# Kernel optimization log

Hardware: AMD Instinct MI355X
Metric: run time of the kernel (lower is better)

The kernel has to match this reference:

```python
"""Hybrid decoder layer (Hymba-style parallel head groups) over all positions at once.

Each layer:
  u = RMSNorm(h)
  one combined input projection of u -> columns partitioned into
    mLSTM group (4 heads): q, k (short causal conv + SiLU), v, output gate o, input gate i, forget gate f
    dilated sliding-window attention group (8 heads): q, k, v (QK-norm + rotary)
  mLSTM: chunkwise-parallel matrix memory with exponential input gate, sigmoid forget gate, max stabiliser
  attention: every head evaluates the three causal dilated patterns (128,1),(512,4),(2048,16);
             the three outputs are combined per position weighted by their softmax denominators
  concat(mLSTM heads, attention heads) -> one output projection -> residual
  u2 = RMSNorm(h); SwiGLU FFN -> residual

Inputs: x (BATCH, SEQ, D_MODEL) float32 plus per-layer parameters stacked over DEPTH.
Output: (BATCH, SEQ, D_MODEL).
"""
import jax
import jax.numpy as jnp
from jax import lax
import numpy as np

D_MODEL = 2048
BATCH = 2
SEQ = 4096
DEPTH = 1

M_HEADS = 4
A_HEADS = 8
M_V_DIM = D_MODEL // 2 // M_HEADS
M_QK_DIM = M_V_DIM // 2
A_HEAD_DIM = D_MODEL // 2 // A_HEADS
M_CHUNK = 64
CONV_WIDTH = 4
GATE_CAP = 15.0
ATTN_PATTERNS = ((128, 1), (512, 4), (2048, 16))
ROPE_THETA = 10000.0
NORM_EPS = 1e-6
D_FF = ((8 * D_MODEL + 3 * 256 - 1) // (3 * 256)) * 256
M_QK_WIDTH = M_HEADS * M_QK_DIM
M_V_WIDTH = M_HEADS * M_V_DIM
A_WIDTH = A_HEADS * A_HEAD_DIM
MIX_WIDTH = M_V_WIDTH + A_WIDTH
SPLIT_SIZES = (M_QK_WIDTH, M_QK_WIDTH, M_V_WIDTH, M_V_WIDTH, M_HEADS, M_HEADS, A_WIDTH, A_WIDTH, A_WIDTH)
IN_WIDTH = 2 * M_QK_WIDTH + 2 * M_V_WIDTH + 2 * M_HEADS + 3 * A_WIDTH


def rms_norm(x, w):
    xf = x.astype(jnp.float32)
    y = xf * lax.rsqrt(jnp.mean(xf * xf, axis=-1, keepdims=True) + NORM_EPS)
    return y * w.astype(jnp.float32)


def to_heads(t, n_heads):
    b, s, _ = t.shape
    return t.reshape(b, s, n_heads, -1).transpose(0, 2, 1, 3)


def from_heads(t):
    b, h, s, d = t.shape
    return t.transpose(0, 2, 1, 3).reshape(b, s, h * d)


def soft_cap(z):
    return GATE_CAP * jnp.tanh(z / GATE_CAP)


def causal_short_conv(x, w, b):
    k_width = w.shape[0]
    s = x.shape[1]
    xp = jnp.pad(x, ((0, 0), (k_width - 1, 0), (0, 0)))
    y = b
    for j in range(k_width):
        y = y + w[j] * xp[:, j:j + s]
    return y


def rope_tables(s, dim):
    inv_freq = ROPE_THETA ** (-jnp.arange(0, dim, 2, dtype=jnp.float32) / dim)
    ang = jnp.arange(s, dtype=jnp.float32)[:, None] * inv_freq[None, :]
    return jnp.cos(ang), jnp.sin(ang)


def apply_rope(x, cos, sin):
    half = x.shape[-1] // 2
    x1, x2 = x[..., :half], x[..., half:]
    return jnp.concatenate([x1 * cos - x2 * sin, x2 * cos + x1 * sin], axis=-1)


def mlstm_chunkwise(q, k, v, i_pre, f_pre):
    """q,k (B,H,S,Dk), v (B,H,S,Dv), i_pre/f_pre (B,H,S) -> h (B,H,S,Dv), all float32."""
    b, h, s, dk = q.shape
    dv = v.shape[-1]
    L = M_CHUNK
    nc = s // L
    q = q.reshape(b, h, nc, L, dk) * (dk ** -0.5)
    k = k.reshape(b, h, nc, L, dk)
    v = v.reshape(b, h, nc, L, dv)
    log_i = i_pre.reshape(b, h, nc, L)
    log_f = jax.nn.log_sigmoid(f_pre).reshape(b, h, nc, L)
    cum_f = jnp.cumsum(log_f, axis=-1)
    g = cum_f[..., -1]
    a = g[..., None] - cum_f + log_i
    m_loc = jnp.max(a, axis=-1)
    w_state = jnp.exp(a - m_loc[..., None])
    kv_c = jnp.einsum('bhcl,bhcld,bhcle->bhcde', w_state, k, v)
    n_c = jnp.einsum('bhcl,bhcld->bhcd', w_state, k)

    def step(carry, inp):
        c_st, n_st, m_st = carry
        kv, nn, ml, gg = inp
        m_new = jnp.maximum(gg + m_st, ml)
        s_old = jnp.exp(gg + m_st - m_new)
        s_new = jnp.exp(ml - m_new)
        c_new = s_old[..., None, None] * c_st + s_new[..., None, None] * kv
        n_new = s_old[..., None] * n_st + s_new[..., None] * nn
        return (c_new, n_new, m_new), (c_st, n_st, m_st)

    init = (jnp.zeros((b, h, dk, dv), jnp.float32), jnp.zeros((b, h, dk), jnp.float32),
            jnp.zeros((b, h), jnp.float32))
    xs = (jnp.moveaxis(kv_c, 2, 0), jnp.moveaxis(n_c, 2, 0), jnp.moveaxis(m_loc, 2, 0), jnp.moveaxis(g, 2, 0))
    _, (c_prev, n_prev, m_prev) = lax.scan(step, init, xs)
    c_prev = jnp.moveaxis(c_prev, 0, 2)
    n_prev = jnp.moveaxis(n_prev, 0, 2)
    m_prev = jnp.moveaxis(m_prev, 0, 2)

    causal = jnp.tril(jnp.ones((L, L), dtype=bool))
    d_log = cum_f[..., :, None] - cum_f[..., None, :] + log_i[..., None, :]
    d_log = jnp.where(causal, d_log, -jnp.inf)
    inter_log = cum_f + m_prev[..., None]
    m_t = jnp.maximum(inter_log, jnp.max(d_log, axis=-1))
    p_intra = jnp.exp(d_log - m_t[..., None])
    w_inter = jnp.exp(inter_log - m_t)
    s_qk = jnp.einsum('bhctd,bhcsd->bhcts', q, k) * p_intra
    num = (w_inter[..., None] * jnp.einsum('bhctd,bhcde->bhcte', q, c_prev)
           + jnp.einsum('bhcts,bhcse->bhcte', s_qk, v))
    den = w_inter * jnp.einsum('bhctd,bhcd->bhct', q, n_prev) + jnp.sum(s_qk, axis=-1)
    out = num / jnp.maximum(jnp.abs(den), jnp.exp(-m_t))[..., None]
    return out.reshape(b, h, s, dv)


def dilated_window_attention(q, k, v, window, dilation):
    """Causal: query t attends to t, t-d, ..., t-window. q,k,v (B,H,S,Dh) float32.
    Returns output (B,H,S,Dh) and log softmax denominator (B,H,S)."""
    b, h, s, dh = q.shape
    w_sub = window // dilation
    L = s // dilation
    nb = -(-L // w_sub)
    lp = nb * w_sub

    def to_sub(t):
        t = t.reshape(b, h, L, dilation, dh).transpose(0, 1, 3, 2, 4)
        return jnp.pad(t, ((0, 0), (0, 0), (0, 0), (0, lp - L), (0, 0)))

    def band(t):
        t = jnp.pad(t, ((0, 0), (0, 0), (0, 0), (w_sub, 0), (0, 0))).reshape(b, h, dilation, nb + 1, w_sub, dh)
        return jnp.concatenate([t[:, :, :, :-1], t[:, :, :, 1:]], axis=4)

    qb = to_sub(q).reshape(b, h, dilation, nb, w_sub, dh)
    kb = band(to_sub(k))
    vb = band(to_sub(v))
    scores = jnp.einsum('bhrnqd,bhrnkd->bhrnqk', qb, kb) * (dh ** -0.5)
    qi = jnp.arange(w_sub)[:, None]
    kj = jnp.arange(2 * w_sub)[None, :]
    blk = jnp.arange(nb)[:, None, None]
    dist = qi + w_sub - kj
    valid = (dist >= 0) & (dist <= w_sub) & (blk * w_sub + kj - w_sub >= 0)
    scores = jnp.where(valid, scores, -jnp.inf)
    m = jnp.max(scores, axis=-1, keepdims=True)
    p = jnp.exp(scores - m)
    den = jnp.sum(p, axis=-1)
    o = jnp.einsum('bhrnqk,bhrnkd->bhrnqd', p, vb) / den[..., None]
    lse = m[..., 0] + jnp.log(den)
    o = o.reshape(b, h, dilation, lp, dh)[:, :, :, :L].transpose(0, 1, 3, 2, 4).reshape(b, h, s, dh)
    lse = lse.reshape(b, h, dilation, lp)[:, :, :, :L].transpose(0, 1, 3, 2).reshape(b, h, s)
    return o, lse


def setup_inputs(seed: int = 0) -> dict:
    key = jax.random.key(seed)
    ks = jax.random.split(key, 20)
    f32 = jnp.float32

    def nrm(k, shape, scale):
        return jax.random.normal(k, shape, f32) * scale

    return {
        "x": nrm(ks[0], (BATCH, SEQ, D_MODEL), 1.0),
        "norm1_w": 1.0 + nrm(ks[1], (DEPTH, D_MODEL), 0.02),
        "w_in": nrm(ks[2], (DEPTH, D_MODEL, IN_WIDTH), D_MODEL ** -0.5),
        "conv_w": nrm(ks[3], (DEPTH, CONV_WIDTH, 2 * M_QK_WIDTH), CONV_WIDTH ** -0.5),
        "conv_b": nrm(ks[4], (DEPTH, 2 * M_QK_WIDTH), 0.01),
        "igate_b": nrm(ks[5], (DEPTH, M_HEADS), 0.1),
        "fgate_b": jnp.linspace(3.0, 6.0, M_HEADS, dtype=f32) + nrm(ks[6], (DEPTH, M_HEADS), 0.1),
        "q_norm_w": 1.0 + nrm(ks[7], (DEPTH, A_HEAD_DIM), 0.02),
        "k_norm_w": 1.0 + nrm(ks[8], (DEPTH, A_HEAD_DIM), 0.02),
        "mlstm_norm_w": 1.0 + nrm(ks[9], (DEPTH, M_HEADS, M_V_DIM), 0.02),
        "attn_norm_w": 1.0 + nrm(ks[10], (DEPTH, A_HEADS, A_HEAD_DIM), 0.02),
        "w_out": nrm(ks[11], (DEPTH, MIX_WIDTH, D_MODEL), MIX_WIDTH ** -0.5),
        "norm2_w": 1.0 + nrm(ks[12], (DEPTH, D_MODEL), 0.02),
        "w_gate": nrm(ks[13], (DEPTH, D_MODEL, D_FF), D_MODEL ** -0.5),
        "w_up": nrm(ks[14], (DEPTH, D_MODEL, D_FF), D_MODEL ** -0.5),
        "w_down": nrm(ks[15], (DEPTH, D_FF, D_MODEL), D_FF ** -0.5),
    }


def reference(x, norm1_w, w_in, conv_w, conv_b, igate_b, fgate_b, q_norm_w, k_norm_w,
              mlstm_norm_w, attn_norm_w, w_out, norm2_w, w_gate, w_up, w_down):
    dtype = x.dtype
    s = x.shape[1]
    cos, sin = rope_tables(s, A_HEAD_DIM)
    split_points = np.cumsum(SPLIT_SIZES)[:-1].tolist()
    h = x
    for l in range(DEPTH):
        u = rms_norm(h, norm1_w[l]).astype(dtype)
        proj = jnp.matmul(u, w_in[l]).astype(jnp.float32)
        mq, mk, mv, mo, mi, mf, aq, ak, av = jnp.split(proj, split_points, axis=-1)

        qk = jax.nn.silu(causal_short_conv(jnp.concatenate([mq, mk], axis=-1),
                                           conv_w[l].astype(jnp.float32), conv_b[l].astype(jnp.float32)))
        mq, mk = qk[..., :M_QK_WIDTH], qk[..., M_QK_WIDTH:]
        i_pre = soft_cap(mi + igate_b[l].astype(jnp.float32)).transpose(0, 2, 1)
        f_pre = soft_cap(mf + fgate_b[l].astype(jnp.float32)).transpose(0, 2, 1)
        hm = mlstm_chunkwise(to_heads(mq, M_HEADS), to_heads(mk, M_HEADS), to_heads(mv, M_HEADS), i_pre, f_pre)
        hm = rms_norm(hm, mlstm_norm_w[l][:, None, :])
        hm = from_heads(hm) * jax.nn.sigmoid(mo)

        qa = apply_rope(rms_norm(to_heads(aq, A_HEADS), q_norm_w[l]), cos, sin)
        ka = apply_rope(rms_norm(to_heads(ak, A_HEADS), k_norm_w[l]), cos, sin)
        va = to_heads(av, A_HEADS)
        outs = []
        lses = []
        for window, dilation in ATTN_PATTERNS:
            o_p, lse_p = dilated_window_attention(qa, ka, va, window, dilation)
            outs.append(o_p)
            lses.append(lse_p)
        alpha = jax.nn.softmax(jnp.stack(lses, axis=0), axis=0)
        ha = jnp.einsum('pbhs,pbhsd->bhsd', alpha, jnp.stack(outs, axis=0))
        ha = from_heads(rms_norm(ha, attn_norm_w[l][:, None, :]))

        mix = jnp.concatenate([hm, ha], axis=-1).astype(dtype)
        h = h + jnp.matmul(mix, w_out[l])

        u2 = rms_norm(h, norm2_w[l]).astype(dtype)
        ff = jax.nn.silu(jnp.matmul(u2, w_gate[l])) * jnp.matmul(u2, w_up[l])
        h = h + jnp.matmul(ff, w_down[l])
    return h.astype(dtype)
```

## Files before the change

kernel.hip:

```cpp
#include <hip/hip_runtime.h>
#include <cstdio>
#include <cstdint>

#define LAS __attribute__((address_space(3)))
#define GAS __attribute__((address_space(1)))
typedef unsigned short bf16;
typedef short bf16x8 __attribute__((ext_vector_type(8)));
typedef short s16x4 __attribute__((ext_vector_type(4)));
typedef float f32x4 __attribute__((ext_vector_type(4)));
typedef float f32x2 __attribute__((ext_vector_type(2)));
typedef unsigned u32x4 __attribute__((ext_vector_type(4)));
typedef unsigned u32x2 __attribute__((ext_vector_type(2)));
typedef __bf16 bf16x2_t __attribute__((ext_vector_type(2)));

constexpr int BATCH = 2, SEQ = 4096, DM = 2048, MTOK = BATCH * SEQ;
constexpr int INW = 6152, NPROJ = 6144, DFF = 5632, NGU = 2 * DFF;
constexpr int PC_MQ = 0, PC_MK = 512, PC_MO = 1024, PC_MV = 2048, PC_AQ = 3072, PC_AK = 4096, PC_AV = 5120;
constexpr float NORM_EPS = 1e-6f;
constexpr int NWAVES = 8;

constexpr size_t MiB = 1u << 20;
constexpr size_t WS_CTL = 0, CTL_ZERO_BYTES = 32 * 1024;
constexpr size_t WS_GLI = 1 * MiB;
constexpr size_t WS_GLF = WS_GLI + 128 * 1024;
// ... 236 lines not shown
    if constexpr (!ALIGN_EPI) { if (wr == 0) PG8_BAR; }
    PG8_BAR;
#undef PG8_SA
#undef PG8_SB
#undef PG8_STAGE
#undef PG8_LDA
#undef PG8_LDB
#undef PG8_MMA
#undef PG8_WAIT_V
#undef PG8_WAIT_L
#undef PG8_BAR
#undef PG8_SCHED
}
}

#define XB_TMO      128
#define XB_XCNT(j)  (256  + 64 * (j))
#define XB_XSUB(j)  (1280 + 64 * (j))
#define XB_XGEN(j)  (2304 + 64 * (j))
#define XB_TOP      3328
#define XB_TOPGEN   3392
#define XCD_BAR_WORDS 3456
#define XB_SPIN_CAP (1u << 18)
__device__ __forceinline__ unsigned xb_ld(unsigned* p)              { return __hip_atomic_load(p, __ATOMIC_RELAXED, __HIP_MEMORY_SCOPE_AGENT); }
__device__ __forceinline__ unsigned xb_add(unsigned* p, unsigned v) { return __hip_atomic_fetch_add(p, v, __ATOMIC_RELAXED, __HIP_MEMORY_SCOPE_AGENT); }
__device__ __forceinline__ unsigned xb_xcc_id() { return (unsigned)__builtin_amdgcn_s_getreg((3 << 11) | 20) & 0xFu; }
#define XB_SPIN(cond, bar) do { unsigned _sp = 0; while (cond) { __builtin_amdgcn_s_sleep(1); \
    if ((++_sp & 255u) == 0u) { if (xb_ld(&(bar)[XB_TMO])) break; if (_sp > XB_SPIN_CAP) { atomicAdd(&(bar)[XB_TMO], 1u); break; } } } } while (0)
struct XcdBarrier { unsigned* bar; unsigned x; volatile LAS unsigned* st; };
__device__ __forceinline__ XcdBarrier xcd_barrier_post(unsigned* bar, volatile LAS unsigned* st) {
    XcdBarrier b; b.bar = bar; b.x = xb_xcc_id(); b.st = st;
    if (threadIdx.x == 0) (void)xb_add(&bar[XB_XCNT(b.x)], 1u);
    return b;
}
__device__ __forceinline__ void xcd_barrier_complete(unsigned* bar, unsigned x, unsigned& nloc, unsigned& nx) {
    const unsigned G = gridDim.x * gridDim.y * gridDim.z;
    unsigned sum, cnt, mine, sp = 0u;
    for (;;) {
        sum = 0u; cnt = 0u; mine = 0u;
#pragma unroll
        for (unsigned j = 0; j < 16; ++j) { const unsigned c = xb_ld(&bar[XB_XCNT(j)]); sum += c; cnt += (c > 0u) ? 1u : 0u; mine = (j == x) ? c : mine; }
        if (sum == G) break;
        __builtin_amdgcn_s_sleep(1);
        if ((++sp & 255u) == 0u) { if (xb_ld(&bar[XB_TMO])) break; if (sp > XB_SPIN_CAP) { atomicAdd(&bar[XB_TMO], 1u); break; } }
    }
    nloc = mine > 0u ? mine : 1u; nx = cnt > 0u ? cnt : 1u;
}
__device__ __forceinline__ void xcd_barrier(const XcdBarrier& b) {
    asm volatile("s_waitcnt vmcnt(0)" ::: "memory");
    __syncthreads();
    if (threadIdx.x == 0) {
        unsigned* bar = b.bar;
        __builtin_amdgcn_s_waitcnt(0);
        unsigned nloc = b.st[0], nx = b.st[1];
        if (nloc == 0u) { xcd_barrier_complete(bar, b.x, nloc, nx); b.st[0] = nloc; b.st[1] = nx; }
        const unsigned old = xb_add(&bar[XB_XSUB(b.x)], 1u);
        const unsigned gen = old / nloc;
        if (old + 1u == (gen + 1u) * nloc) {
            __builtin_amdgcn_fence(__ATOMIC_RELEASE, "agent");
            asm volatile("s_waitcnt vmcnt(0)" ::: "memory");
            const unsigned og = xb_add(&bar[XB_TOP], 1u);
            const unsigned tg = og / nx;
            if (og + 1u == (tg + 1u) * nx) xb_add(&bar[XB_TOPGEN], 1u);
            else XB_SPIN(xb_ld(&bar[XB_TOPGEN]) == tg, bar);
            __builtin_amdgcn_fence(__ATOMIC_ACQUIRE, "agent");
            xb_add(&bar[XB_XGEN(b.x)], 1u);
            asm volatile("s_waitcnt vmcnt(0)" ::: "memory");
        } else {
            XB_SPIN(xb_ld(&bar[XB_XGEN(b.x)]) == gen, bar);
            __builtin_amdgcn_fence(__ATOMIC_ACQUIRE, "agent");
            asm volatile("s_waitcnt vmcnt(0)" ::: "memory");
        }
    }
    __syncthreads();
}

struct Args {
    const float* x; const float* norm1_w; const float* w_in; const float* conv_w; const float* conv_b; const float* igate_b; const float* fgate_b;
    const float* q_norm_w; const float* k_norm_w; const float* mlstm_norm_w; const float* attn_norm_w; const float* w_out; const float* norm2_w;
    const float* w_gate; const float* w_up; const float* w_down;
    float* out; unsigned char* ws; int dry; int pad;
};

struct TItem { const float* W; bf16* WT; const float* kscale; int ldw, K, nsrc0, ndst0, k0; };
__device__ __forceinline__ void titem_load(const TItem& t, f32x4 (&v)[8], int lane) {
    const float* src = t.W + (size_t)(t.k0 + (lane >> 3)) * t.ldw + t.nsrc0 + (lane & 7) * 4;
#pragma unroll
    for (int i = 0; i < 8; ++i) v[i] = __builtin_nontemporal_load((const f32x4*)(src + (size_t)(8 * i) * t.ldw));
}
__device__ __forceinline__ void titem_finish(const TItem& t, const f32x4 (&v)[8], LAS float* scr, int lane) {
#pragma unroll
    for (int i = 0; i < 8; ++i) { const int kk = 8 * i + (lane >> 3); const float sc = t.kscale ? t.kscale[t.k0 + kk] : 1.0f; LAS float* d = scr + kk * 33 + (lane & 7) * 4;
        d[0] = v[i][0] * sc; d[1] = v[i][1] * sc; d[2] = v[i][2] * sc; d[3] = v[i][3] * sc; }
    LDS_WAIT(); asm volatile("" ::: "memory");
    const int c = lane & 7;
#pragma unroll
    for (int j = 0; j < 4; ++j) { const int n = (lane >> 3) + 8 * j; const LAS float* s = scr + (8 * c) * 33 + n;
        u32x4 o; o.x = cvtpk(s[0 * 33], s[1 * 33]); o.y = cvtpk(s[2 * 33], s[3 * 33]); o.z = cvtpk(s[4 * 33], s[5 * 33]); o.w = cvtpk(s[6 * 33], s[7 * 33]);
        *(u32x4*)(t.WT + (size_t)(t.ndst0 + n) * t.K + t.k0 + 8 * c) = o; }
    LDS_WAIT(); asm volatile("" ::: "memory");
}
__device__ __forceinline__ int win_src_col(int nd) {
    if (nd < 1024) return nd;
    if (nd < 2048) return nd + 1024;
    if (nd < 3072) return nd - 1024;
    return nd + 8;
}


__device__ __forceinline__ float scan_add64(float v, int lane) {
#pragma unroll
    for (int o = 1; o < 64; o <<= 1) { const float t = __shfl_up(v, o); if (lane >= o) v += t; }
    return v;
}
__device__ __forceinline__ float scan_max64(float v, int lane) {
#pragma unroll
    for (int o = 1; o < 64; o <<= 1) { const float t = __shfl_up(v, o); if (lane >= o) v = fmaxf(v, t); }
    return v;
}
__device__ __forceinline__ void conv_issue(const bf16* proj, int b, int c, int col0, int tid, u32x4 (&raw)[2][4]) {
    const int rr = tid >> 4, cc = (tid & 15) * 8;
#pragma unroll
    for (int half = 0; half < 2; ++half)
#pragma unroll
        for (int j = 0; j < 4; ++j) { const int tt = c * 64 + rr + 32 * half - 3 + j; const int ttc = tt < 0 ? 0 : tt;
            raw[half][j] = *(const u32x4*)(proj + (size_t)(b * SEQ + ttc) * NPROJ + col0 + cc); }
}
template <bool ROWW>
__device__ __forceinline__ void conv_finish(const u32x4 (&raw)[2][4], const float* conv_w, const float* conv_b, int c, int ch0, float rscale, float wlane, LAS unsigned char* tile, int tid) {
    const int rr = tid >> 4, cc = (tid & 15) * 8;
    float w[4][8], bb[8];
#pragma unroll
    for (int j = 0; j < 4; ++j) { const f32x4 w0 = *(const f32x4*)(conv_w + j * 1024 + ch0 + cc), w1 = *(const f32x4*)(conv_w + j * 1024 + ch0 + cc + 4);
        w[j][0] = w0[0]; w[j][1] = w0[1]; w[j][2] = w0[2]; w[j][3] = w0[3]; w[j][4] = w1[0]; w[j][5] = w1[1]; w[j][6] = w1[2]; w[j][7] = w1[3]; }
    { const f32x4 b0 = *(const f32x4*)(conv_b + ch0 + cc), b1 = *(const f32x4*)(conv_b + ch0 + cc + 4);
      bb[0] = b0[0]; bb[1] = b0[1]; bb[2] = b0[2]; bb[3] = b0[3]; bb[4] = b1[0]; bb[5] = b1[1]; bb[6] = b1[2]; bb[7] = b1[3]; }
#pragma unroll
    for (int half = 0; half < 2; ++half) {
        const int l = rr + 32 * half, t = c * 64 + l;
        float y[8];
#pragma unroll
        for (int e = 0; e < 8; ++e) y[e] = bb[e];
#pragma unroll
        for (int j = 0; j < 4; ++j) { const bool inb = (t - 3 + j) >= 0; u32x4 rz = raw[half][j];
            rz.x = inb ? rz.x : 0u; rz.y = inb ? rz.y : 0u; rz.z = inb ? rz.z : 0u; rz.w = inb ? rz.w : 0u;
            float x[8]; unpack8(rz, x);
#pragma unroll
            for (int e = 0; e < 8; ++e) y[e] += w[j][e] * x[e]; }
        float sc = rscale;
        if (ROWW) sc *= __shfl(wlane, l);
#pragma unroll
        for (int e = 0; e < 8; ++e) y[e] = y[e] * __builtin_amdgcn_rcpf(1.0f + __expf(-y[e])) * sc;
        *(LAS u32x4*)(tile + l * 288 + cc * 2) = pack8(y);
    }
}
__device__ __forceinline__ void v_issue(const bf16* proj, int b, int c, int h, int tid, u32x4 (&vv)[4]) {
#pragma unroll
    for (int p = 0; p < 4; ++p) { const int row = p * 16 + (tid >> 5), ch = tid & 31;
        vv[p] = *(const u32x4*)(proj + (size_t)(b * SEQ + c * 64 + row) * NPROJ + PC_MV + h * 256 + ch * 8); }
}
__device__ __forceinline__ void v_store(const u32x4 (&vv)[4], LAS unsigned char* tile, int tid) {
#pragma unroll
    for (int p = 0; p < 4; ++p) { const int row = p * 16 + (tid >> 5), ch = tid & 31;
        *(LAS u32x4*)(tile + row * 544 + ch * 16) = vv[p]; }
}

__device__ __forceinline__ void q_prep(const bf16* qrow, const float* rcos, const float* rsin, const float* qnw, int tq, int g, bf16x8 (&qf)[4]) {
    float q[4][8]; float ss = 0.f;
#pragma unroll
    for (int ks = 0; ks < 4; ++ks) { const u32x4 raw = *(const u32x4*)(qrow + 32 * ks + 8 * g); unpack8(raw, q[ks]);
#pragma unroll
        for (int e = 0; e < 8; ++e) ss += q[ks][e] * q[ks][e]; }
    ss = xg_sum(ss);
    const float rq = __builtin_amdgcn_rsqf(ss * (1.0f / 128.0f) + NORM_EPS);
#pragma unroll
// ... 54 lines not shown
            const float a0 = __builtin_amdgcn_exp2f(l0 - mref), a1 = __builtin_amdgcn_exp2f(l1 - mref);
            l_run[gi] = (g == 0) ? a0 + a1 : 0.f;
            const bf16* p0 = po0 + trow * 1024 + h * 128 + g * 8; const bf16* p1 = po1 + trow * 1024 + h * 128 + g * 8;
#pragma unroll
            for (int np = 0; np < 4; ++np) { const u32x4 x0 = *(const u32x4*)(p0 + 32 * np), x1 = *(const u32x4*)(p1 + 32 * np); float f0[8], f1[8]; unpack8(x0, f0); unpack8(x1, f1);
#pragma unroll
                for (int e = 0; e < 4; ++e) { o[gi][2 * np][e] = a0 * f0[e] + a1 * f1[e]; o[gi][2 * np + 1][e] = a0 * f0[4 + e] + a1 * f1[4 + e]; } }
        }
    } else {
#pragma unroll
        for (int gi = 0; gi < 2; ++gi)
#pragma unroll
            for (int nf = 0; nf < 8; ++nf) o[gi][nf] = (f32x4){0.f, 0.f, 0.f, 0.f};
    }
    const float SC = 0.08838834764831845f * 1.4426950408889634f;
    const float nmref = -mref;
#define AT_SM(gi, kt, s0, s1) do { \
                float x[8]; float ps = 0.f; \
                _Pragma("unroll") for (int e = 0; e < 8; ++e) { const int kj = 32 * (kt) + 16 * (e >> 2) + 4 * g + (e & 3); const float sv = (e < 4) ? s0[e & 3] : s1[e & 3]; \
                    const bool valid = (kj >= qi[gi]) && (kj <= qi[gi] + 128); \
                    const float pe = __builtin_amdgcn_exp2f(__builtin_fmaf(sv, SC, nmref)); \
                    x[e] = valid ? pe : 0.f; ps += x[e]; } \
                l_run[gi] += ps; \
                const u32x4 pw = pack8(x); pb[gi] = __builtin_bit_cast(bf16x8, pw); } while (0)
#define AT_ONE(gi, kt) do { \
            f32x4 sA = {0.f, 0.f, 0.f, 0.f}, sB = {0.f, 0.f, 0.f, 0.f}; \
            _Pragma("unroll") for (int ks = 0; ks < 4; ++ks) { \
                const bf16x8 k0 = *(const LAS bf16x8*)(Kt + j * 288 + (32 * ks + 8 * g) * 2), k1 = *(const LAS bf16x8*)(Kt + (16 + j) * 288 + (32 * ks + 8 * g) * 2); \
                sA = MFMA16(k0, qf[gi][ks], sA); sB = MFMA16(k1, qf[gi][ks], sB); } \
            bf16x8 pb[2]; AT_SM(gi, kt, sA, sB); \
            _Pragma("unroll") for (int nf = 0; nf < 8; ++nf) { \
                const s16x4 a0 = vtr(Vt + (4 * g + qp) * 288 + (16 * nf + 4 * p) * 2), a1 = vtr(Vt + (16 + 4 * g + qp) * 288 + (16 * nf + 4 * p) * 2); \
                o[gi][nf] = MFMA16(cat4(a0, a1), pb[gi], o[gi][nf]); } } while (0)
#define AT_STEP(kt, setn, setw) do { \
        LAS unsigned char* Kt = lds + ((kt) & 1) * 18432; LAS unsigned char* Vt = Kt + 9216; \
        AT_ISSUE(setn, (kt) + 2); \
        const bool act0 = (kt) >= lo0 && (kt) <= lo0 + 4, act1 = (kt) >= lo1 && (kt) <= lo1 + 4; \
        if (act0 && act1) { \
            f32x4 sA[2], sB[2]; sA[0] = (f32x4){0.f, 0.f, 0.f, 0.f}; sA[1] = sA[0]; sB[0] = sA[0]; sB[1] = sA[0]; \
            _Pragma("unroll") for (int ks = 0; ks < 4; ++ks) { \
                const bf16x8 k0 = *(const LAS bf16x8*)(Kt + j * 288 + (32 * ks + 8 * g) * 2), k1 = *(const LAS bf16x8*)(Kt + (16 + j) * 288 + (32 * ks + 8 * g) * 2); \
                sA[0] = MFMA16(k0, qf[0][ks], sA[0]); sB[0] = MFMA16(k1, qf[0][ks], sB[0]); sA[1] = MFMA16(k0, qf[1][ks], sA[1]); sB[1] = MFMA16(k1, qf[1][ks], sB[1]); } \
            bf16x8 pb[2]; \
            AT_SM(0, kt, sA[0], sB[0]); AT_SM(1, kt, sA[1], sB[1]); \
            _Pragma("unroll") for (int nf = 0; nf < 8; ++nf) { \
                const s16x4 a0 = vtr(Vt + (4 * g + qp) * 288 + (16 * nf + 4 * p) * 2), a1 = vtr(Vt + (16 + 4 * g + qp) * 288 + (16 * nf + 4 * p) * 2); \
                const bf16x8 vf = cat4(a0, a1); \
                o[0][nf] = MFMA16(vf, pb[0], o[0][nf]); o[1][nf] = MFMA16(vf, pb[1], o[1][nf]); } \
        } else if (act0) { AT_ONE(0, kt); } else if (act1) { AT_ONE(1, kt); } \
        if ((kt) + 1 < 8) AT_WRITE(setw, (kt) + 1); \
        WG_BAR(); } while (0)
#pragma unroll 1
    for (int kt = kt0; kt < 8; kt += 2) { AT_STEP(kt, 0, 1); AT_STEP(kt + 1, 1, 0); }
#undef AT_STEP
#undef AT_ONE
#undef AT_SM
#undef AT_ISSUE
#undef AT_WRITE
    f32x4 anwv[8];
    if (FINAL) {
#pragma unroll
        for (int nf = 0; nf < 8; ++nf) anwv[nf] = *(const f32x4*)(anw + h * 128 + 16 * nf + 4 * g);
    }
#pragma unroll
    for (int gi = 0; gi < 2; ++gi) {
        float lr = l_run[gi]; lr = xg_sum(lr);
        const float inv = __builtin_amdgcn_rcpf(lr);
        const float lse2 = mref + __log2f(lr);
        const size_t trow = (size_t)(b * SEQ + tq[gi]);
        if (!FINAL) {
            bf16* pp = po0 + trow * 1024 + h * 128 + g * 8;
#pragma unroll
            for (int np = 0; np < 4; ++np) { const f32x4 va = o[gi][2 * np] * inv, vb = o[gi][2 * np + 1] * inv; u32x4 ww; ww.x = cvtpk(va[0], va[1]); ww.y = cvtpk(va[2], va[3]); ww.z = cvtpk(vb[0], vb[1]); ww.w = cvtpk(vb[2], vb[3]);
                if (!dry) *(u32x4*)(pp + 32 * np) = ww; }
            if (g == 0 && !dry) pl0[trow * 8 + h] = lse2;
        } else {
            bf16* qrow = proj + trow * NPROJ + PC_AQ + h * 128;
            float ss = 0.f;
#pragma unroll
            for (int nf = 0; nf < 8; ++nf) { const f32x4 v = o[gi][nf] * inv; o[gi][nf] = v; ss += (v[0] * v[0] + v[1] * v[1]) + (v[2] * v[2] + v[3] * v[3]); }
            ss = xg_sum(ss);
            const float rn = __builtin_amdgcn_rsqf(ss * (1.0f / 128.0f) + NORM_EPS);
#pragma unroll
            for (int nf = 0; nf < 8; ++nf) { const int e = 16 * nf + 4 * g; const f32x4 w = anwv[nf]; const f32x4 v = o[gi][nf] * rn * w;
                u32x2 ww; ww.x = cvtpk(v[0], v[1]); ww.y = cvtpk(v[2], v[3]); if (!dry) *(u32x2*)(qrow + e) = ww; }
        }
    }
}

#ifndef PROBE_PHASE
#define PROBE_PHASE -1
#endif
#define REP_BEGIN(k) for (int rep_ = (PROBE_PHASE == (k)) ? 0 : 1; rep_ < 2; ++rep_) { const bool dry = (rep_ == 0) && (a.dry != 0); (void)dry; \
    int tid = threadIdx.x; asm volatile("" : "+v"(tid)); const int lane = tid & 63, wave = __builtin_amdgcn_readfirstlane(tid >> 6); \
    const int gw = vcu * NWAVES + wave, gt = vcu * (NWAVES * 64) + tid; (void)lane; (void)wave; (void)gw; (void)gt;
#define REP_END }

__global__ void __launch_bounds__(NWAVES * 64, 2) hymba_fwd(Args a) {
    extern __shared__ __attribute__((aligned(16))) unsigned char lds_raw[];
    LAS unsigned char* lds = (LAS unsigned char*)lds_raw;
    volatile LAS unsigned* MISC = (volatile LAS unsigned*)(lds + MISC_OFF);
    const int tid = threadIdx.x, lane = tid & 63, wave = __builtin_amdgcn_readfirstlane(tid >> 6);
    const int G = gridDim.x; const int bx = blockIdx.x; const int vcu = (G % 8 == 0) ? (bx % 8) * (G / 8) + bx / 8 : bx;
    unsigned char* ws = a.ws;
    unsigned* ctl = (unsigned*)(ws + WS_CTL);
    float* gli = (float*)(ws + WS_GLI); float* glf = (float*)(ws + WS_GLF); float* sumsq = (float*)(ws + WS_SUMSQ);
    float* msc_g = (float*)(ws + WS_MSC); float* msc_ml = msc_g + 512; float* msc_mp = msc_g + 1024;
    float* ncb = (float*)(ws + WS_NC);
    float* rcos = (float*)(ws + WS_COS); float* rsin = (float*)(ws + WS_SIN);
    bf16* WinT = (bf16*)(ws + WS_WIN); bf16* kvT = (bf16*)(ws + WS_KV); bf16* Ub = (bf16*)(ws + WS_U); bf16* H1b = (bf16*)(ws + WS_U);
    bf16* proj = (bf16*)(ws + WS_PROJ); bf16* FF = (bf16*)(ws + WS_PROJ);
    bf16* op0 = (bf16*)(ws + WS_OP0); bf16* op1 = (bf16*)(ws + WS_OP1); float* pl0 = (float*)(ws + WS_PL0); float* pl1 = (float*)(ws + WS_PL1);
    bf16* WoutT = (bf16*)(ws + WS_WOUT); bf16* WguT = (bf16*)(ws + WS_WGU); bf16* WdnT = (bf16*)(ws + WS_WDN);

    for (int u = tid; u < (LDS_BYTES - MISC_OFF) / 4; u += NWAVES * 64) ((LAS unsigned*)(lds + MISC_OFF))[u] = 0u;
    __syncthreads();
    XcdBarrier bar = xcd_barrier_post(ctl + CW_BAR, MISC + 8);
    const int NGW = G * NWAVES, NGT = G * NWAVES * 64;

    REP_BEGIN(0)
        for (int i = gt; i < MTOK; i += NGT) sumsq[i] = 0.f;
        for (int i = gt; i < SEQ * 64; i += NGT) {
            const int pos = i >> 6, fi = i & 63;
            const float invf = (float)exp2(-(double)fi * (13.287712379549449 / 64.0));
            const float ang = (float)pos * invf;
            const double rev = (double)ang * 0.15915494309189535; const double fr_ = rev - rint(rev);
            const float ar = (float)(fr_ * 6.283185307179586);
            rcos[i] = cosf(ar); rsin[i] = sinf(ar);
        }
        {
            LAS float* scr = (LAS float*)(lds + wave * 16384);
            constexpr int I_IN = (DM / 64) * (NPROJ / 32), I_OUT = (DM / 64) * (DM / 32), I_GU = (DM / 64) * (NGU / 32), I_DN = (DFF / 64) * (DM / 32);
            constexpr int NITEMS = I_IN + I_OUT + I_GU;
            auto decode = [&](int it) -> TItem {
                TItem t; int r = it;
                if (r < I_IN) { const int nblk = NPROJ / 32, kb = r / nblk, nb = r % nblk; t = TItem{a.w_in, WinT, nullptr, INW, DM, win_src_col(nb * 32), nb * 32, kb * 64}; return t; } r -= I_IN;
                if (r < I_OUT) { const int nblk = DM / 32, kb = r / nblk, nb = r % nblk; t = TItem{a.w_out, WoutT, nullptr, DM, DM, nb * 32, nb * 32, kb * 64}; return t; } r -= I_OUT;
                { const int nblk = NGU / 32, kb = r / nblk, nb = r % nblk; const int nd = nb * 32, pn = nd >> 8, j = nd & 255;
                    t = TItem{(j < 128) ? a.w_gate : a.w_up, WguT, a.norm2_w, DFF, DM, pn * 128 + (j & 127), nd, kb * 64}; return t; }
            };
            int it = gw;
            if (it < NITEMS) {
                TItem cur = decode(it); f32x4 vc[8]; titem_load(cur, vc, lane);
                for (;;) {
                    const int nx = it + NGW; const bool more = nx < NITEMS;
                    TItem nt = cur; f32x4 vn[8];
                    if (more) { nt = decode(nx); titem_load(nt, vn, lane); }
                    titem_finish(cur, vc, scr, lane);
                    if (!more) break;
                    cur = nt; it = nx;
#pragma unroll
                    for (int i = 0; i < 8; ++i) vc[i] = vn[i];
                }
            }
        }
        __syncthreads();
        LAS float* wg = (LAS float*)lds;
        for (int k = tid; k < DM; k += NWAVES * 64) { const f32x4 g0 = *(const f32x4*)(a.w_in + (size_t)k * INW + 3072), g1 = *(const f32x4*)(a.w_in + (size_t)k * INW + 3076);
            wg[0 * DM + k] = g0[0]; wg[1 * DM + k] = g0[1]; wg[2 * DM + k] = g0[2]; wg[3 * DM + k] = g0[3];
            wg[4 * DM + k] = g1[0]; wg[5 * DM + k] = g1[1]; wg[6 * DM + k] = g1[2]; wg[7 * DM + k] = g1[3]; }
        __syncthreads();
        f32x4 w1v[8];
#pragma unroll
        for (int j = 0; j < 8; ++j) w1v[j] = ((const f32x4*)a.norm1_w)[lane + 64 * j];
        for (int m = gw; m < MTOK; m += NGW) {
            const f32x4* xr = (const f32x4*)(a.x + (size_t)m * DM) + lane;
            f32x4 v[8]; float s = 0.f;
#pragma unroll
            for (int j = 0; j < 8; ++j) { v[j] = __builtin_nontemporal_load(xr + 64 * j); s += (v[j][0] * v[j][0] + v[j][1] * v[j][1]) + (v[j][2] * v[j][2] + v[j][3] * v[j][3]); }
            const float rstd = __builtin_amdgcn_rsqf(wave_sum(s) * (1.0f / DM) + NORM_EPS);
            u32x2* o8 = (u32x2*)(Ub + (size_t)m * DM) + lane;
#pragma unroll
            for (int j = 0; j < 8; ++j) { v[j] = v[j] * rstd * w1v[j]; u32x2 w; w.x = cvtpk(v[j][0], v[j][1]); w.y = cvtpk(v[j][2], v[j][3]); o8[64 * j] = w; }
            float z = 0.f;
#pragma unroll 1
            for (int gi = 0; gi < 8; ++gi) { float t = 0.f;
#pragma unroll
                for (int j = 0; j < 8; ++j) { const f32x4 w4 = *(const LAS f32x4*)(wg + gi * DM + 256 * j + 4 * lane); t += (v[j][0] * w4[0] + v[j][1] * w4[1]) + (v[j][2] * w4[2] + v[j][3] * w4[3]); }
                t = wave_sum(t); z = (lane == gi) ? t : z; }
            if (lane < 8) {
                const int hh = lane & 3;
                if (lane < 4) { gli[m * 4 + hh] = 15.0f * tanhf((z + a.igate_b[hh]) * (1.0f / 15.0f)); }
                else { const float fp = 15.0f * tanhf((z + a.fgate_b[hh]) * (1.0f / 15.0f)); glf[m * 4 + hh] = -log1pf(expf(-fp)); }
            }
        }
    REP_END
    xcd_barrier(bar);

    REP_BEGIN(1)
        pg8::Gemm g{Ub, WinT, MTOK, NPROJ, DM, DM}; pg8::StaticOrder S; S.init(MTOK, NPROJ, G, bx);
        pg8::EpiBf16 E{proj, NPROJ};
        pg8::gemm_phase<pg8::EpiBf16, true>(lds, g, S, E);
    REP_END
    xcd_barrier(bar);

    REP_BEGIN(2)
        {
            const int c0 = 4 * (tid & 15), rstride = NGT >> 4;
            for (int which = 0; which < 2; ++which) {
                const float* nw = which ? a.k_norm_w : a.q_norm_w; const int colb = which ? PC_AK : PC_AQ;
                const f32x4 w1 = *(const f32x4*)(nw + c0), w2 = *(const f32x4*)(nw + 64 + c0);
                for (int idx0 = gt >> 4; idx0 < MTOK * 8; idx0 += 4 * rstride) {
                    u32x2 r1[4], r2[4]; f32x4 cs[4], sn[4];
#pragma unroll
                    for (int q = 0; q < 4; ++q) { const int idx = idx0 + q * rstride;
                        if (idx < MTOK * 8) { const int m = idx >> 3, hh = idx & 7, pos = m & (SEQ - 1); const bf16* kp = proj + (size_t)m * NPROJ + colb + hh * 128;
                            r1[q] = *(const u32x2*)(kp + c0); r2[q] = *(const u32x2*)(kp + 64 + c0); cs[q] = *(const f32x4*)(rcos + pos * 64 + c0); sn[q] = *(const f32x4*)(rsin + pos * 64 + c0); } }
#pragma unroll
                    for (int q = 0; q < 4; ++q) { const int idx = idx0 + q * rstride;
                        if (idx < MTOK * 8) { const int m = idx >> 3, hh = idx & 7; bf16* kp = proj + (size_t)m * NPROJ + colb + hh * 128;
                            float x1[4] = {bf_lo(r1[q].x), bf_hi(r1[q].x), bf_lo(r1[q].y), bf_hi(r1[q].y)}, x2[4] = {bf_lo(r2[q].x), bf_hi(r2[q].x), bf_lo(r2[q].y), bf_hi(r2[q].y)};
                            float ss = 0.f;
#pragma unroll
                            for (int e = 0; e < 4; ++e) ss += x1[e] * x1[e] + x2[e] * x2[e];
                            ss = row16_sum(ss);
                            const float rk = __builtin_amdgcn_rsqf(ss * (1.0f / 128.0f) + NORM_EPS);
                            float o1[4], o2[4];
#pragma unroll
                            for (int e = 0; e < 4; ++e) { const float y1 = x1[e] * rk * w1[e], y2 = x2[e] * rk * w2[e]; o1[e] = y1 * cs[q][e] - y2 * sn[q][e]; o2[e] = y2 * cs[q][e] + y1 * sn[q][e]; }
                            u32x2 wv; wv.x = cvtpk(o1[0], o1[1]); wv.y = cvtpk(o1[2], o1[3]); if (!dry) *(u32x2*)(kp + c0) = wv;
                            wv.x = cvtpk(o2[0], o2[1]); wv.y = cvtpk(o2[2], o2[3]); if (!dry) *(u32x2*)(kp + 64 + c0) = wv; } }
                }
            }
        }
        LAS unsigned char* KW = lds; LAS unsigned char* VT = lds + 36864;
        const int g = lane >> 4, qp = (lane & 15) >> 2, p = lane & 3;
        for (int u = vcu; u < 256; u += G) {
            const int b = u >> 7, h = (u >> 5) & 3, c0 = 2 * (u & 31);
            const int tok = b * SEQ + c0 * 64 + lane;
            const float liA = gli[tok * 4 + h], lfA = glf[tok * 4 + h], liB = gli[(tok + 64) * 4 + h], lfB = glf[(tok + 64) * 4 + h];
            u32x4 rawA[2][4], rawB[2][4], vA[4], vB[4];
            conv_issue(proj, b, c0, PC_MK + h * 128, tid, rawA); v_issue(proj, b, c0, h, tid, vA);
            conv_issue(proj, b, c0 + 1, PC_MK + h * 128, tid, rawB); v_issue(proj, b, c0 + 1, h, tid, vB);
            const float cfA = scan_add64(lfA, lane), cfB = scan_add64(lfB, lane);
            const float gA = __shfl(cfA, 63), gB = __shfl(cfB, 63);
// ... 112 lines not shown
                const float wiv = __expf(mprev - Mv), emtv = __expf(-cf - Mv);
                float so_u = 0.f, m_u = 0.f;
                if (hh == 0) {
                    const float gsum = __shfl(cf, 63);
                    const float av = gsum + bvec;
                    const float mlA = wave_max(av);
                    m_u = fmaxf(gsum + mprev, mlA);
                    so_u = __expf(gsum + mprev - m_u);
                    if (wave == 0) WL[lane] = __expf(av - mlA) * __expf(mlA - m_u);
                }
                conv_finish<false>(rawq, a.conv_w, a.conv_b, c, h * 128, 0.08838834764831845f, 0.f, QT, tid);
                if (hh == 0) {
#pragma unroll
                    for (int it = 0; it < 8; ++it) cv[it] = *(const u32x4*)(csrc + (size_t)it * 32 * 128);
                }
                conv_finish<false>(rawk, a.conv_w, a.conv_b, c, 512 + h * 128, 1.0f, 0.f, KT, tid);
                v_store(vv, VT, tid);
                if (hh == 0) {
#pragma unroll
                    for (int it = 0; it < 8; ++it) *(LAS u32x4*)(CP + (it * 32 + (tid >> 4)) * 288 + (tid & 15) * 16) = cv[it];
                    if (tid < 128) NP[tid] = npv;
                }
                const int t_ = 16 * (wave & 3) + j;
                const bf16* orow_ = proj + (size_t)(b * SEQ + c * 64 + t_) * NPROJ;
                u32x2 mo_pre[8];
#pragma unroll
                for (int ef = 0; ef < 8; ++ef) mo_pre[ef] = *(const u32x2*)(orow_ + PC_MO + h * 256 + 128 * eh + 16 * ef + 4 * g);
                __syncthreads();
                const int t = 16 * tf + j;
                const float M_t = __shfl(Mv, t), wi_t = __shfl(wiv, t), emt_t = __shfl(emtv, t);
                bf16x8 qf[4];
#pragma unroll
                for (int ks = 0; ks < 4; ++ks) qf[ks] = *(const LAS bf16x8*)(QT + t * 288 + (32 * ks + 8 * g) * 2);
                float sp[4][4]; float rowsum = 0.f;
#pragma unroll
                for (int sf = 0; sf < 4; ++sf) {
                    f32x4 sa = {0.f, 0.f, 0.f, 0.f};
#pragma unroll
                    for (int ks = 0; ks < 4; ++ks) { const bf16x8 kfr = *(const LAS bf16x8*)(KT + (16 * sf + j) * 288 + (32 * ks + 8 * g) * 2); sa = MFMA16(kfr, qf[ks], sa); }
#pragma unroll
                    for (int rg = 0; rg < 4; ++rg) { const int sidx = 16 * sf + 4 * g + rg; const float bs = __shfl(bvec, sidx);
                        const float pv = (sidx <= t) ? __expf(bs - M_t) : 0.f; sp[sf][rg] = sa[rg] * pv; rowsum += sp[sf][rg]; }
                }
                bf16x8 pb[2];
#pragma unroll
                for (int kk = 0; kk < 2; ++kk) { float tmp[8] = {sp[2 * kk][0], sp[2 * kk][1], sp[2 * kk][2], sp[2 * kk][3], sp[2 * kk + 1][0], sp[2 * kk + 1][1], sp[2 * kk + 1][2], sp[2 * kk + 1][3]};
                    const u32x4 w = pack8(tmp); pb[kk] = __builtin_bit_cast(bf16x8, w); }
                f32x4 ai[8], ae[8];
#pragma unroll
                for (int ef = 0; ef < 8; ++ef) { ai[ef] = (f32x4){0.f, 0.f, 0.f, 0.f}; ae[ef] = (f32x4){0.f, 0.f, 0.f, 0.f}; }
#pragma unroll
                for (int kk = 0; kk < 2; ++kk) {
#pragma unroll
                    for (int ef = 0; ef < 8; ++ef) { const int col = 128 * eh + 16 * ef + 4 * p;
                        const bf16x8 af = cat4(vtr(VT + (32 * kk + 4 * g + qp) * 544 + col * 2), vtr(VT + (32 * kk + 16 + 4 * g + qp) * 544 + col * 2));
                        ai[ef] = MFMA16(af, pb[kk], ai[ef]); }
                }
#pragma unroll
                for (int ef = 0; ef < 8; ++ef) {
#pragma unroll
                    for (int ks = 0; ks < 4; ++ks) { const bf16x8 cfr = *(const LAS bf16x8*)(CP + (128 * eh + 16 * ef + j) * 288 + (32 * ks + 8 * g) * 2); ae[ef] = MFMA16(cfr, qf[ks], ae[ef]); }
                }
                float qn = 0.f;
#pragma unroll
                for (int ks = 0; ks < 4; ++ks) { float qv[8]; unpack8(__builtin_bit_cast(u32x4, qf[ks]), qv);
#pragma unroll
                    for (int e = 0; e < 8; ++e) qn += qv[e] * NP[32 * ks + 8 * g + e]; }
                qn = xg_sum(qn);
                rowsum = xg_sum(rowsum);
                const float den = wi_t * qn + rowsum;
                const float dinv = __builtin_amdgcn_rcpf(fmaxf(fabsf(den), emt_t));
                float ssq = 0.f;
#pragma unroll
                for (int ef = 0; ef < 8; ++ef) { ai[ef] = (ae[ef] * wi_t + ai[ef]) * dinv; ssq += (ai[ef][0] * ai[ef][0] + ai[ef][1] * ai[ef][1]) + (ai[ef][2] * ai[ef][2] + ai[ef][3] * ai[ef][3]); }
                f32x4 nwv[8];
#pragma unroll
                for (int ef = 0; ef < 8; ++ef) nwv[ef] = *(const f32x4*)(a.mlstm_norm_w + h * 256 + 128 * eh + 16 * ef + 4 * g);
                ssq = xg_sum(ssq);
                if (g == 0) XCH[eh * 64 + t] = ssq;
                __syncthreads();
                const float rn = __builtin_amdgcn_rsqf((XCH[t] + XCH[64 + t]) * (1.0f / 256.0f) + NORM_EPS);
                bf16* orow = proj + (size_t)(b * SEQ + c * 64 + t) * NPROJ;
#pragma unroll
                for (int ef = 0; ef < 8; ++ef) { const int e = 128 * eh + 16 * ef + 4 * g;
                    const f32x4 nw = nwv[ef];
                    const u32x2 mo = mo_pre[ef];
                    const float mof[4] = {bf_lo(mo.x), bf_hi(mo.x), bf_lo(mo.y), bf_hi(mo.y)};
                    float r4[4];
#pragma unroll
                    for (int e2 = 0; e2 < 4; ++e2) r4[e2] = ai[ef][e2] * rn * nw[e2] * __builtin_amdgcn_rcpf(1.0f + __expf(-mof[e2]));
                    u32x2 w; w.x = cvtpk(r4[0], r4[1]); w.y = cvtpk(r4[2], r4[3]); if (!dry) *(u32x2*)(orow + PC_MV + h * 256 + e) = w; }
                if (hh == 0) {
                    f32x4 acc[8][2]; f32x4 accn = {0.f, 0.f, 0.f, 0.f};
#pragma unroll
                    for (int df = 0; df < 8; ++df) { acc[df][0] = (f32x4){0.f, 0.f, 0.f, 0.f}; acc[df][1] = (f32x4){0.f, 0.f, 0.f, 0.f}; }
#pragma unroll
                    for (int kk = 0; kk < 2; ++kk) {
                        const f32x4 wlo = *(const LAS f32x4*)(WL + 32 * kk + 4 * g), whi = *(const LAS f32x4*)(WL + 32 * kk + 16 + 4 * g);
                        const float wrow[8] = {wlo[0], wlo[1], wlo[2], wlo[3], whi[0], whi[1], whi[2], whi[3]};
                        bf16x8 bfr[2];
#pragma unroll
                        for (int ef = 0; ef < 2; ++ef) { const int col = 32 * wave + 16 * ef + 4 * p;
                            const bf16x8 raw = cat4(vtr(VT + (32 * kk + 4 * g + qp) * 544 + col * 2), vtr(VT + (32 * kk + 16 + 4 * g + qp) * 544 + col * 2));
                            float fv[8]; unpack8(__builtin_bit_cast(u32x4, raw), fv);
#pragma unroll
                            for (int e = 0; e < 8; ++e) fv[e] *= wrow[e];
                            const u32x4 pw = pack8(fv); bfr[ef] = __builtin_bit_cast(bf16x8, pw); }
                        float wc0[8];
#pragma unroll
                        for (int e = 0; e < 8; ++e) wc0[e] = (j == 0) ? wrow[e] : 0.f;
                        const u32x4 pwn = pack8(wc0); const bf16x8 bwn = __builtin_bit_cast(bf16x8, pwn);
#pragma unroll
                        for (int df = 0; df < 8; ++df) { const int col = 16 * df + 4 * p;
                            const bf16x8 af = cat4(vtr(KT + (32 * kk + 4 * g + qp) * 288 + col * 2), vtr(KT + (32 * kk + 16 + 4 * g + qp) * 288 + col * 2));
                            acc[df][0] = MFMA16(af, bfr[0], acc[df][0]); acc[df][1] = MFMA16(af, bfr[1], acc[df][1]);
                            if (df == wave) accn = MFMA16(af, bwn, accn); }
                    }
#pragma unroll
                    for (int ef = 0; ef < 2; ++ef) { const int e = 32 * wave + 16 * ef + j;
#pragma unroll
                        for (int df = 0; df < 8; ++df) { LAS u32x2* cp_ = (LAS u32x2*)(CP + e * 288 + (16 * df + 4 * g) * 2); const u32x2 old = *cp_; const f32x4 v = acc[df][ef];
                            u32x2 w; w.x = cvtpk(so_u * bf_lo(old.x) + v[0], so_u * bf_hi(old.x) + v[1]); w.y = cvtpk(so_u * bf_lo(old.y) + v[2], so_u * bf_hi(old.y) + v[3]); *cp_ = w; } }
                    if (j == 0) {
#pragma unroll
                        for (int rg = 0; rg < 4; ++rg) { const int d_ = 16 * wave + 4 * g + rg; NP[d_] = so_u * NP[d_] + accn[rg]; } }
                    mprev = m_u;
                }
                __syncthreads();
            }
        }
        for (int pidx = vcu; pidx < 256; pidx += G) {
            const AUnit ua{0, (pidx >> 5) & 7, 1, 0, pidx & 31, op0, pl0}, ub{1, (pidx >> 5) & 7, 1, 0, pidx & 31, op0, pl0};
            attn_pair<true>(proj, rcos, rsin, a.q_norm_w, mref, a.attn_norm_w, ua, ub, lds, op1, pl1, tid, dry);
        }
    REP_END
    xcd_barrier(bar);

    REP_BEGIN(6)
        pg8::Gemm g{proj + PC_MV, WoutT, MTOK, DM, DM, NPROJ}; pg8::StaticOrder S; S.init(MTOK, DM, G, bx);
        pg8::EpiRes1 E{a.x, a.out, H1b, sumsq, DM, dry};
        pg8::gemm_phase<pg8::EpiRes1, false>(lds, g, S, E);
    REP_END
    xcd_barrier(bar);

    REP_BEGIN(7)
        pg8::Gemm g{H1b, WguT, MTOK, NGU, DM, DM}; pg8::StaticOrder S; S.init(MTOK, NGU, G, bx);
        LAS float* rsl = (LAS float*)(lds + RING_BYTES);
        {
            float sv[8]; unsigned okm = 0u;
#pragma unroll
            for (int i = 0; i < 8; ++i) { pg8::Unit uu; const bool ok = S.next(i, uu); okm |= (ok ? 1u : 0u) << i; sv[i] = sumsq[(ok ? uu.pm : 0) * 256 + (tid & 255)]; }
#pragma unroll
            for (int i = 0; i < 8; ++i) if (tid < 256 && ((okm >> i) & 1u)) rsl[i * 256 + tid] = __builtin_amdgcn_rsqf(sv[i] * (1.0f / DM) + NORM_EPS);
        }
        __syncthreads();
        pg8::EpiSwiGLU E{FF, DFF, rsl, sumsq};
        pg8::gemm_phase<pg8::EpiSwiGLU, true>(lds, g, S, E);
        if (rep_ == 1) {
            const int nfull = (MTOK / 256) * (NGU / 256) - 5 * G;
            const int nidle = G - nfull;
            if (G == 256 ? (bx >= nfull) : true) {
                LAS float* scr = (LAS float*)(lds + wave * 16384);
                constexpr int I_DN = (DFF / 64) * (DM / 32);
                const int w0 = (G == 256) ? (bx - nfull) * NWAVES + wave : gw, nw = (G == 256) ? nidle * NWAVES : NGW;
                for (int it = w0; it < I_DN; it += nw) { const int nblk = DM / 32, kb = it / nblk, nb = it % nblk;
                    const TItem t{a.w_down, WdnT, nullptr, DM, DFF, nb * 32, nb * 32, kb * 64}; f32x4 v[8]; titem_load(t, v, lane); titem_finish(t, v, scr, lane); }
            }
        }
    REP_END
    xcd_barrier(bar);

    REP_BEGIN(8)
        pg8::Gemm g{FF, WdnT, MTOK, DM, DFF, DFF}; pg8::StaticOrder S; S.init(MTOK, DM, G, bx);
        pg8::EpiRes2 E{H1b, a.out, DM, dry};
        pg8::gemm_phase<pg8::EpiRes2, false>(lds, g, S, E);
    REP_END
}

extern "C" void kernel_launch(void* const* d_in, const int* in_sizes, int n_in, void* d_out, int out_size, void* d_ws, size_t ws_size, hipStream_t stream) {
    static int grid = 0;
    if (grid == 0) {
        if (n_in != 16 || in_sizes[0] != MTOK * DM || out_size != MTOK * DM || ws_size < WS_END) { fprintf(stderr, "kernel_launch: unexpected shapes (n_in %d in0 %d out %d ws %zu)\n", n_in, n_in > 0 ? in_sizes[0] : -1, out_size, ws_size); grid = -1; return; }
        int dev = 0, cus = 0;
        if (hipGetDevice(&dev) != hipSuccess || hipDeviceGetAttribute(&cus, hipDeviceAttributeMultiprocessorCount, dev) != hipSuccess || cus <= 0) cus = 256;
        if (hipFuncSetAttribute((const void*)hymba_fwd, hipFuncAttributeMaxDynamicSharedMemorySize, LDS_BYTES) != hipSuccess) { fprintf(stderr, "kernel_launch: hipFuncSetAttribute failed\n"); grid = -1; return; }
        (void)hipGetLastError();
        grid = cus;
    }
    if (grid < 0) return;
    if (hipMemsetAsync((char*)d_ws + WS_CTL, 0, CTL_ZERO_BYTES, stream) != hipSuccess) { fprintf(stderr, "kernel_launch: memset failed\n"); return; }
    Args a{};
    a.x = (const float*)d_in[0]; a.norm1_w = (const float*)d_in[1]; a.w_in = (const float*)d_in[2]; a.conv_w = (const float*)d_in[3]; a.conv_b = (const float*)d_in[4];
    a.igate_b = (const float*)d_in[5]; a.fgate_b = (const float*)d_in[6]; a.q_norm_w = (const float*)d_in[7]; a.k_norm_w = (const float*)d_in[8];
    a.mlstm_norm_w = (const float*)d_in[9]; a.attn_norm_w = (const float*)d_in[10]; a.w_out = (const float*)d_in[11]; a.norm2_w = (const float*)d_in[12];
    a.w_gate = (const float*)d_in[13]; a.w_up = (const float*)d_in[14]; a.w_down = (const float*)d_in[15];
    a.out = (float*)d_out; a.ws = (unsigned char*)d_ws; a.dry = (PROBE_PHASE >= 0) ? 1 : 0;
    hipLaunchKernelGGL(hymba_fwd, dim3(grid), dim3(NWAVES * 64), LDS_BYTES, stream, a);
}
```

Before: 837.9 us.

## Permute w_out K order to widen mix writes and prefetch norm scales

Adds a K-row permutation when transposing w_out to bf16, so the mLSTM and attention outputs that feed the out projection can be stored as 16-byte vectors instead of 8-byte ones, with each lane writing contiguous 8-element groups. The permutation keeps the GEMM result unchanged because the weight rows are reordered to match the new column layout of the mix buffer. The weight-transpose loop now also loads the per-K norm scale alongside the weight prefetch, replacing a dependent load inside the finish step. The last transpose iteration issues a redundant reload to keep the code branch-free, and the change only stays correct if every writer of the mix columns follows the same permutation.

```diff
diff --git a/kernel.hip b/kernel.hip
--- a/kernel.hip
+++ b/kernel.hip
@@ -342,15 +342,17 @@
     float* out; unsigned char* ws; int dry; int pad;
 };
 
-struct TItem { const float* W; bf16* WT; const float* kscale; int ldw, K, nsrc0, ndst0, k0; };
-__device__ __forceinline__ void titem_load(const TItem& t, f32x4 (&v)[8], int lane) {
-    const float* src = t.W + (size_t)(t.k0 + (lane >> 3)) * t.ldw + t.nsrc0 + (lane & 7) * 4;
-#pragma unroll
-    for (int i = 0; i < 8; ++i) v[i] = __builtin_nontemporal_load((const f32x4*)(src + (size_t)(8 * i) * t.ldw));
-}
-__device__ __forceinline__ void titem_finish(const TItem& t, const f32x4 (&v)[8], LAS float* scr, int lane) {
-#pragma unroll
-    for (int i = 0; i < 8; ++i) { const int kk = 8 * i + (lane >> 3); const float sc = t.kscale ? t.kscale[t.k0 + kk] : 1.0f; LAS float* d = scr + kk * 33 + (lane & 7) * 4;
+struct TItem { const float* W; bf16* WT; const float* kscale; int ldw, K, nsrc0, ndst0, k0, kperm; };
+__device__ __forceinline__ void titem_load(const TItem& t, f32x4 (&v)[8], float (&ks)[8], const float* ksafe, int lane) {
+    const float* src = t.W + (size_t)t.k0 * t.ldw + t.nsrc0 + (lane & 7) * 4;
+    const float* kp = (t.kscale ? t.kscale : ksafe) + t.k0 + (lane >> 3);
+#pragma unroll
+    for (int i = 0; i < 8; ++i) { const int kk = 8 * i + (lane >> 3); const int kr = t.kperm ? (32 * (kk >> 5) + 16 * ((kk >> 2) & 1) + 4 * ((kk >> 3) & 3) + (kk & 3)) : kk;
+        v[i] = __builtin_nontemporal_load((const f32x4*)(src + (size_t)kr * t.ldw)); ks[i] = kp[8 * i]; }
+}
+__device__ __forceinline__ void titem_finish(const TItem& t, const f32x4 (&v)[8], const float (&ks)[8], LAS float* scr, int lane) {
+#pragma unroll
+    for (int i = 0; i < 8; ++i) { const int kk = 8 * i + (lane >> 3); const float sc = t.kscale ? ks[i] : 1.0f; LAS float* d = scr + kk * 33 + (lane & 7) * 4;
         d[0] = v[i][0] * sc; d[1] = v[i][1] * sc; d[2] = v[i][2] * sc; d[3] = v[i][3] * sc; }
     LDS_WAIT(); asm volatile("" ::: "memory");
     const int c = lane & 7;
@@ -571,8 +573,8 @@
             ss = xg_sum(ss);
             const float rn = __builtin_amdgcn_rsqf(ss * (1.0f / 128.0f) + NORM_EPS);
 #pragma unroll
-            for (int nf = 0; nf < 8; ++nf) { const int e = 16 * nf + 4 * g; const f32x4 w = anwv[nf]; const f32x4 v = o[gi][nf] * rn * w;
-                u32x2 ww; ww.x = cvtpk(v[0], v[1]); ww.y = cvtpk(v[2], v[3]); if (!dry) *(u32x2*)(qrow + e) = ww; }
+            for (int np = 0; np < 4; ++np) { const f32x4 va = o[gi][2 * np] * rn * anwv[2 * np], vb = o[gi][2 * np + 1] * rn * anwv[2 * np + 1];
+                u32x4 ww; ww.x = cvtpk(va[0], va[1]); ww.y = cvtpk(va[2], va[3]); ww.z = cvtpk(vb[0], vb[1]); ww.w = cvtpk(vb[2], vb[3]); if (!dry) *(u32x4*)(qrow + 32 * np + 8 * g) = ww; }
         }
     }
 }
@@ -623,23 +625,23 @@
             constexpr int NITEMS = I_IN + I_OUT + I_GU;
             auto decode = [&](int it) -> TItem {
                 TItem t; int r = it;
-                if (r < I_IN) { const int nblk = NPROJ / 32, kb = r / nblk, nb = r % nblk; t = TItem{a.w_in, WinT, nullptr, INW, DM, win_src_col(nb * 32), nb * 32, kb * 64}; return t; } r -= I_IN;
-                if (r < I_OUT) { const int nblk = DM / 32, kb = r / nblk, nb = r % nblk; t = TItem{a.w_out, WoutT, nullptr, DM, DM, nb * 32, nb * 32, kb * 64}; return t; } r -= I_OUT;
+                if (r < I_IN) { const int nblk = NPROJ / 32, kb = r / nblk, nb = r % nblk; t = TItem{a.w_in, WinT, nullptr, INW, DM, win_src_col(nb * 32), nb * 32, kb * 64, 0}; return t; } r -= I_IN;
+                if (r < I_OUT) { const int nblk = DM / 32, kb = r / nblk, nb = r % nblk; t = TItem{a.w_out, WoutT, nullptr, DM, DM, nb * 32, nb * 32, kb * 64, 1}; return t; } r -= I_OUT;
                 { const int nblk = NGU / 32, kb = r / nblk, nb = r % nblk; const int nd = nb * 32, pn = nd >> 8, j = nd & 255;
-                    t = TItem{(j < 128) ? a.w_gate : a.w_up, WguT, a.norm2_w, DFF, DM, pn * 128 + (j & 127), nd, kb * 64}; return t; }
+                    t = TItem{(j < 128) ? a.w_gate : a.w_up, WguT, a.norm2_w, DFF, DM, pn * 128 + (j & 127), nd, kb * 64, 0}; return t; }
             };
             int it = gw;
             if (it < NITEMS) {
-                TItem cur = decode(it); f32x4 vc[8]; titem_load(cur, vc, lane);
+                TItem cur = decode(it); f32x4 vc[8]; float kc[8]; titem_load(cur, vc, kc, a.norm2_w, lane);
                 for (;;) {
                     const int nx = it + NGW; const bool more = nx < NITEMS;
-                    TItem nt = cur; f32x4 vn[8];
-                    if (more) { nt = decode(nx); titem_load(nt, vn, lane); }
-                    titem_finish(cur, vc, scr, lane);
+                    f32x4 vn[8]; float kn[8];
+                    const TItem nt = decode(more ? nx : it); titem_load(nt, vn, kn, a.norm2_w, lane);
+                    titem_finish(cur, vc, kc, scr, lane);
                     if (!more) break;
                     cur = nt; it = nx;
 #pragma unroll
-                    for (int i = 0; i < 8; ++i) vc[i] = vn[i];
+                    for (int i = 0; i < 8; ++i) { vc[i] = vn[i]; kc[i] = kn[i]; }
                 }
             }
         }
@@ -918,14 +920,13 @@
                 const float rn = __builtin_amdgcn_rsqf((XCH[t] + XCH[64 + t]) * (1.0f / 256.0f) + NORM_EPS);
                 bf16* orow = proj + (size_t)(b * SEQ + c * 64 + t) * NPROJ;
 #pragma unroll
-                for (int ef = 0; ef < 8; ++ef) { const int e = 128 * eh + 16 * ef + 4 * g;
-                    const f32x4 nw = nwv[ef];
-                    const u32x2 mo = mo_pre[ef];
-                    const float mof[4] = {bf_lo(mo.x), bf_hi(mo.x), bf_lo(mo.y), bf_hi(mo.y)};
-                    float r4[4];
-#pragma unroll
-                    for (int e2 = 0; e2 < 4; ++e2) r4[e2] = ai[ef][e2] * rn * nw[e2] * __builtin_amdgcn_rcpf(1.0f + __expf(-mof[e2]));
-                    u32x2 w; w.x = cvtpk(r4[0], r4[1]); w.y = cvtpk(r4[2], r4[3]); if (!dry) *(u32x2*)(orow + PC_MV + h * 256 + e) = w; }
+                for (int k2 = 0; k2 < 4; ++k2) { float r8[8];
+#pragma unroll
+                    for (int hi = 0; hi < 2; ++hi) { const int ef = 2 * k2 + hi; const f32x4 nw = nwv[ef]; const u32x2 mo = mo_pre[ef];
+                        const float mof[4] = {bf_lo(mo.x), bf_hi(mo.x), bf_lo(mo.y), bf_hi(mo.y)};
+#pragma unroll
+                        for (int e2 = 0; e2 < 4; ++e2) r8[4 * hi + e2] = ai[ef][e2] * rn * nw[e2] * __builtin_amdgcn_rcpf(1.0f + __expf(-mof[e2])); }
+                    if (!dry) *(u32x4*)(orow + PC_MV + h * 256 + 128 * eh + 32 * k2 + 8 * g) = pack8(r8); }
                 if (hh == 0) {
                     f32x4 acc[8][2]; f32x4 accn = {0.f, 0.f, 0.f, 0.f};
 #pragma unroll
@@ -1000,7 +1001,7 @@
                 constexpr int I_DN = (DFF / 64) * (DM / 32);
                 const int w0 = (G == 256) ? (bx - nfull) * NWAVES + wave : gw, nw = (G == 256) ? nidle * NWAVES : NGW;
                 for (int it = w0; it < I_DN; it += nw) { const int nblk = DM / 32, kb = it / nblk, nb = it % nblk;
-                    const TItem t{a.w_down, WdnT, nullptr, DM, DFF, nb * 32, nb * 32, kb * 64}; f32x4 v[8]; titem_load(t, v, lane); titem_finish(t, v, scr, lane); }
+                    const TItem t{a.w_down, WdnT, nullptr, DM, DFF, nb * 32, nb * 32, kb * 64, 0}; f32x4 v[8]; float kq[8]; titem_load(t, v, kq, a.norm2_w, lane); titem_finish(t, v, kq, scr, lane); }
             }
         }
     REP_END
```

New measurement: 836.3 us. About the same (-0.2%).
